# Optimization experiments

Hardware: AMD Instinct MI355X
Metric: run time of the kernel (lower is better)

Reference implementation:

```python
import jax, jax.numpy as jnp
from jax import lax

D_MODEL = 2048
BATCH = 2
SEQ = 4096
DEPTH = 2
DEC_BATCH = 8
DEC_SEQ = 8
PAST_LEN = 16384
PAGE_SIZE = 128

D_A = D_MODEL // 2
DH_A = 128
H_A = D_A // DH_A
D_B = D_MODEL - D_A
DH_B = 64
H_B = D_B // DH_B
LORA_W = 96
LORA_A = 96
LORA_G = 256
B_COLS = 3 * D_B + LORA_W + LORA_A + LORA_G
SPLIT_B = [D_B, 2 * D_B, 3 * D_B, 3 * D_B + LORA_W, 3 * D_B + LORA_W + LORA_A]
IN_COLS = 3 * D_A + B_COLS
POOL_WINDOWS = (2, 4, 8, 16)
N_POOL_GROUPS = len(POOL_WINDOWS)
G_POOL = D_MODEL // N_POOL_GROUPS
POOL_BUF = max(POOL_WINDOWS) - 1
D_FF = 4 * D_MODEL
N_AB = (DEPTH + 1) // 2
N_C = DEPTH // 2
Q_BLOCK = 128
EPS_RMS = 1e-6
EPS_LNX = 64e-5


def rms_norm(x, g):
    xf = x.astype(jnp.float32)
    y = xf * lax.rsqrt(jnp.mean(xf * xf, axis=-1, keepdims=True) + EPS_RMS)
    return (y * g.astype(jnp.float32)).astype(x.dtype)


def adaln(c, w_ada, b_ada):
    mod = jax.nn.silu(c) @ w_ada + b_ada
    return jnp.split(mod[:, None, :], 6, axis=-1)


def modulate(x, g, shift, scale):
    return rms_norm(x, g) * (1 + scale) + shift


def stick_breaking(q, q_pos, k, v, k_pos, bias):
    z = (jnp.einsum('bqhd,bkhd->bhqk', q, k).astype(jnp.float32) * (DH_A ** -0.5)
         + bias.astype(jnp.float32)[None, :, None, None])
    mask = k_pos[None, :] < q_pos[:, None]
    neg = jnp.where(mask, jax.nn.log_sigmoid(-z), 0.0)
    after = lax.cumsum(neg, axis=3, reverse=True) - neg
    w = jnp.where(mask, jnp.exp(jax.nn.log_sigmoid(z) + after), 0.0)
    return jnp.einsum('bhqk,bkhd->bqhd', w.astype(v.dtype), v)


def stick_breaking_prompt(q, k, v, bias):
    Bt, S = q.shape[:2]
    nb = S // Q_BLOCK
    pos = jnp.arange(S, dtype=jnp.int32)
    qb = q.reshape(Bt, nb, Q_BLOCK, H_A, DH_A).transpose(1, 0, 2, 3, 4)
    qpos = pos.reshape(nb, Q_BLOCK)
    out = lax.map(lambda blk: stick_breaking(blk[0], blk[1], k, v, pos, bias), (qb, qpos))
    return out.transpose(1, 0, 2, 3, 4).reshape(Bt, S, H_A, DH_A)


def make_attend(past, bias):
    if past is None:
        return lambda q, k, v: stick_breaking_prompt(q, k, v, bias)
    k_past, v_past = past

    def attend(q, k, v):
        n_past, T = k_past.shape[1], q.shape[1]
        kf = jnp.concatenate([k_past, k], axis=1)
        vf = jnp.concatenate([v_past, v], axis=1)
        q_pos = n_past + jnp.arange(T, dtype=jnp.int32)
        k_pos = jnp.arange(n_past + T, dtype=jnp.int32)
        return stick_breaking(q, q_pos, kf, vf, k_pos, bias)
    return attend


def rwkv7_scan(r, decay, k, v, kk, a, s0):
    def step(S, inp):
        r_t, w_t, k_t, v_t, kk_t, a_t = inp
        sa = jnp.einsum('bhvk,bhk->bhv', S, -kk_t)
        S = (S * w_t[:, :, None, :] + sa[..., None] * (kk_t * a_t)[:, :, None, :]
             + v_t[..., None] * k_t[:, :, None, :])
        return S, jnp.einsum('bhvk,bhk->bhv', S, r_t)
    xs = tuple(jnp.swapaxes(t, 0, 1) for t in (r, decay, k, v, kk, a))
    S, y = lax.scan(step, s0, xs)
    return jnp.swapaxes(y, 0, 1), S


def rwkv7_branch(pb, pb_prev, s0, W, i):
    Bt, T, _ = pb.shape
    f32 = jnp.float32
    heads = lambda t: t.reshape(Bt, T, H_B, DH_B)
    z = pb + W['mu_shift'][i] * (jnp.concatenate([pb_prev, pb[:, :-1]], axis=1) - pb)
    zr, zk, zv, zw, za, zg = jnp.split(z, SPLIT_B, axis=-1)
    w_log = -jax.nn.softplus(-(W['w0'][i] + jnp.tanh(zw) @ W['w_up'][i])) - 0.5
    decay = jnp.exp(-jnp.exp(w_log.astype(f32)))
    a = jax.nn.sigmoid(W['a0'][i] + za @ W['a_up'][i])
    g = jax.nn.sigmoid(zg) @ W['g_up'][i]
    kk = heads((zk * W['k_k'][i]).astype(f32))
    kk = kk * lax.rsqrt(jnp.sum(kk * kk, axis=-1, keepdims=True) + 1e-12)
    k = zk * (1 + (a - 1) * W['k_a'][i])
    r4, k4, v4, a4 = [heads(t.astype(f32)) for t in (zr, k, zv, a)]
    y, s_new = rwkv7_scan(r4, heads(decay), k4, v4, kk, a4, s0.astype(f32))
    mean = jnp.mean(y, axis=-1, keepdims=True)
    var = jnp.mean(jnp.square(y - mean), axis=-1, keepdims=True)
    y = ((y - mean) * lax.rsqrt(var + EPS_LNX)).reshape(Bt, T, D_B) * W['lnx_g'][i] + W['lnx_b'][i]
    bonus = jnp.sum(r4 * k4 * W['r_k'][i], axis=-1, keepdims=True) * v4
    y = y + bonus.reshape(Bt, T, D_B)
    return (y * g).astype(pb.dtype), s_new


def ab_mixer(h, attend, shift_prev, s0, W, i):
    Bt, T, _ = h.shape
    p = h @ W['w_in'][i]
    q = p[..., :D_A].reshape(Bt, T, H_A, DH_A)
    k = p[..., D_A:2 * D_A].reshape(Bt, T, H_A, DH_A)
    v = p[..., 2 * D_A:3 * D_A].reshape(Bt, T, H_A, DH_A)
    o_a = attend(q, k, v).reshape(Bt, T, D_A)
    pb = p[..., 3 * D_A:]
    o_b, s_new = rwkv7_branch(pb, shift_prev[:, None, :], s0, W, i)
    out = jnp.concatenate([o_a, o_b.astype(o_a.dtype)], axis=-1) @ W['w_out'][i]
    return out, k, v, pb[:, -1], s_new


def pool_mixer(ext, n_prev, pos0, w_pool, pool_scale):
    Bt, L, _ = ext.shape
    T = L - n_prev
    xf = ext.astype(jnp.float32)
    csum = jnp.concatenate([jnp.zeros_like(xf[:, :1]), jnp.cumsum(xf, axis=1)], axis=1)
    t_ext = jnp.arange(n_prev, L, dtype=jnp.int32)
    pos = pos0 + jnp.arange(T, dtype=jnp.int32)
    cur = xf[:, n_prev:]
    groups = []
    for gi, wlen in enumerate(POOL_WINDOWS):
        sl = slice(gi * G_POOL, (gi + 1) * G_POOL)
        lo = jnp.maximum(t_ext + 1 - wlen, 0)
        win = csum[:, t_ext + 1, sl] - csum[:, lo, sl]
        cnt = jnp.minimum(wlen, pos + 1).astype(jnp.float32)
        groups.append(win / cnt[None, :, None] - cur[..., sl])
    m = jnp.stack(groups, axis=2)
    y = jnp.einsum('btgc,gcd->btgd', m, w_pool.astype(jnp.float32)).reshape(Bt, T, D_MODEL)
    return (y * pool_scale).astype(ext.dtype)


def mlp(h, w1, w2):
    return jnp.square(jax.nn.relu(h @ w1)) @ w2


def trunk(x, c, pos0, past_kv, shift0, wkv0, pool0, W):
    ks, vs, wkvs, shifts, pools = [], [], [], [], []
    for l in range(DEPTH):
        mod = adaln(c, W['w_ada'][l], W['b_ada'][l])
        g = W['norm_g'][l]
        h = modulate(x, g[0], mod[0], mod[1])
        if l % 2 == 0:
            i = l // 2
            attend = make_attend(None if past_kv is None else past_kv[i], W['sb_bias'][i])
            out, k_new, v_new, sh, s_new = ab_mixer(h, attend, shift0[i], wkv0[i], W, i)
            ks.append(k_new)
            vs.append(v_new)
            shifts.append(sh)
            wkvs.append(s_new)
        else:
            j = l // 2
            ext = jnp.concatenate([pool0[j].astype(h.dtype), h], axis=1)
            out = pool_mixer(ext, pool0[j].shape[1], pos0, W['w_pool'][j], W['pool_scale'][j])
            pools.append(ext[:, -POOL_BUF:])
        x = x + mod[2] * rms_norm(out, g[1])
        h = modulate(x, g[2], mod[3], mod[4])
        x = x + mod[5] * rms_norm(mlp(h, W['w_mlp1'][l], W['w_mlp2'][l]), g[3])
    return (x, jnp.stack(ks, axis=1), jnp.stack(vs, axis=1), jnp.stack(wkvs, axis=0),
            jnp.stack(shifts, axis=0), jnp.stack(pools, axis=0))


def setup_inputs(seed: int = 0) -> dict:
    key = jax.random.key(seed)
    keys = iter(jax.random.split(key, 48))
    f32 = jnp.float32
    nrm = lambda shape, s: jax.random.normal(next(keys), shape, f32) * s
    n_pages = PAST_LEN // PAGE_SIZE
    n_used = DEC_BATCH * n_pages
    n_pool = n_used + (n_used + 3) // 4
    perm = jax.random.permutation(next(keys), n_pool)
    page_table = perm[:n_used].reshape(DEC_BATCH, n_pages).astype(jnp.int32)
    return {
        'x_prompt': nrm((BATCH, SEQ, D_MODEL), 1.0),
        'x_sample': nrm((DEC_BATCH, DEC_SEQ, D_MODEL), 1.0),
        'cache_k': nrm((n_pool, N_AB, PAGE_SIZE, H_A, DH_A), 1.0),
        'cache_v': nrm((n_pool, N_AB, PAGE_SIZE, H_A, DH_A), 1.0),
        'page_table': page_table,
        'state_wkv': nrm((N_AB, DEC_BATCH, H_B, DH_B, DH_B), 1.0),
        'state_shift': nrm((N_AB, DEC_BATCH, B_COLS), 1.0),
        'state_pool': nrm((N_C, DEC_BATCH, POOL_BUF, D_MODEL), 1.0),
        'c_prompt': nrm((BATCH, D_MODEL), 1.0),
        'c_sample': nrm((DEC_BATCH, D_MODEL), 1.0),
        'w_ada': nrm((DEPTH, D_MODEL, 6 * D_MODEL), 0.5 * D_MODEL ** -0.5),
        'b_ada': nrm((DEPTH, 6 * D_MODEL), 0.01),
        'norm_g': 1.0 + nrm((DEPTH, 4, D_MODEL), 0.05),
        'w_in': nrm((N_AB, D_MODEL, IN_COLS), D_MODEL ** -0.5),
        'w_out': nrm((N_AB, D_MODEL, D_MODEL), D_MODEL ** -0.5),
        'sb_bias': -6.0 + nrm((N_AB, H_A), 0.5),
        'mu_shift': jax.random.uniform(next(keys), (N_AB, B_COLS), f32),
        'w0': -1.0 + nrm((N_AB, D_B), 0.5),
        'w_up': nrm((N_AB, LORA_W, D_B), 0.1 * LORA_W ** -0.5),
        'a0': nrm((N_AB, D_B), 0.1),
        'a_up': nrm((N_AB, LORA_A, D_B), 0.1 * LORA_A ** -0.5),
        'g_up': nrm((N_AB, LORA_G, D_B), LORA_G ** -0.5),
        'k_k': 0.85 + nrm((N_AB, D_B), 0.05),
        'k_a': 1.0 + nrm((N_AB, D_B), 0.05),
        'r_k': nrm((N_AB, H_B, DH_B), 0.1),
        'lnx_g': 1.0 + nrm((N_AB, D_B), 0.05),
        'lnx_b': nrm((N_AB, D_B), 0.01),
        'w_pool': nrm((N_C, N_POOL_GROUPS, G_POOL, G_POOL), G_POOL ** -0.5),
        'pool_scale': 1.0 + nrm((N_C, D_MODEL), 0.1),
        'w_mlp1': nrm((DEPTH, D_MODEL, D_FF), D_MODEL ** -0.5),
        'w_mlp2': nrm((DEPTH, D_FF, D_MODEL), D_FF ** -0.5),
    }


def reference(x_prompt, x_sample, cache_k, cache_v, page_table, state_wkv, state_shift, state_pool,
              c_prompt, c_sample, w_ada, b_ada, norm_g, w_in, w_out, sb_bias, mu_shift, w0, w_up, a0,
              a_up, g_up, k_k, k_a, r_k, lnx_g, lnx_b, w_pool, pool_scale, w_mlp1, w_mlp2):
    W = {'w_ada': w_ada, 'b_ada': b_ada, 'norm_g': norm_g, 'w_in': w_in, 'w_out': w_out,
         'sb_bias': sb_bias, 'mu_shift': mu_shift, 'w0': w0, 'w_up': w_up, 'a0': a0, 'a_up': a_up,
         'g_up': g_up, 'k_k': k_k, 'k_a': k_a, 'r_k': r_k, 'lnx_g': lnx_g, 'lnx_b': lnx_b,
         'w_pool': w_pool, 'pool_scale': pool_scale, 'w_mlp1': w_mlp1, 'w_mlp2': w_mlp2}
    bp, bs = x_prompt.shape[0], x_sample.shape[0]
    shift0 = jnp.zeros((N_AB, bp, B_COLS), x_prompt.dtype)
    wkv0 = jnp.zeros((N_AB, bp, H_B, DH_B, DH_B), jnp.float32)
    pool0 = jnp.zeros((N_C, bp, 0, D_MODEL), x_prompt.dtype)
    y_prompt, k_p, v_p, wkv_p, sh_p, pool_p = trunk(x_prompt, c_prompt, 0, None, shift0, wkv0, pool0, W)
    past_len = page_table.shape[1] * PAGE_SIZE
    past_kv = [(cache_k[page_table, i].reshape(bs, past_len, H_A, DH_A),
                cache_v[page_table, i].reshape(bs, past_len, H_A, DH_A)) for i in range(N_AB)]
    y_sample, k_s, v_s, wkv_s, sh_s, pool_s = trunk(x_sample, c_sample, past_len, past_kv,
                                                    state_shift, state_wkv, state_pool, W)
    return (y_prompt, y_sample, k_p, v_p, k_s, v_s, wkv_p, wkv_s, sh_p, sh_s, pool_p, pool_s)
```

## Files before the change

### kernel.hip

```cpp
#include <hip/hip_runtime.h>
#include <cstdio>
#include <cstdint>
namespace pg8 {
#define PG8_LAS __attribute__((address_space(3)))
typedef unsigned short bf16_t;
typedef short bf16x8 __attribute__((ext_vector_type(8)));
typedef float f32x4 __attribute__((ext_vector_type(4)));
typedef unsigned u32x4 __attribute__((ext_vector_type(4)));
constexpr int BM = 256, BK = 64, HALF = 128, HTB = HALF * BK * 2  , STAGE_BYTES = 8 * HTB, NXCD = 8, WGM = 8;

__host__ __device__ __forceinline__ int lds_byte(int r, int c) { const int st = (r >> 4) * 2 + (c >> 5), rr = r & 15, cc = c & 31, ob = rr * 64 + cc * 2; return st * 1024 + (ob ^ (((ob >> 9) & 1) << 5)); }
__host__ __device__ __forceinline__ void stage_rc(int b, int& R, int& C) { const int st = b / 1024, sb = b % 1024, swz = sb ^ (((sb >> 9) & 1) << 5); R = (st >> 1) * 16 + swz / 64; C = (st & 1) * 32 + (swz % 64) / 2; }
__host__ __device__ __forceinline__ int perm32(int rho) { const int n = rho >> 4, i = rho & 15; return 8 * (i >> 2) + 4 * n + (i & 3); }

struct Unit { int pm, pn, kc; };
struct Gemm { const bf16_t* A; const bf16_t* Bt; int M, N, K, lda, ldb; };

struct StaticOrder {
    int nM, nN, nwg, G, c;
    __host__ __device__ void init(int M, int N, int G_, int c_) { nM = M / BM; nN = N / BM; nwg = nM * nN; G = G_; c = c_; }
    __host__ __device__ bool next(int i, Unit& u) const {
        const long L = (long)i * G + c; if (L >= nwg) return false;
        int wgid = (int)L; { const int q = nwg / NXCD, r = nwg % NXCD, xcd = wgid % NXCD, off = wgid / NXCD; wgid = (xcd < r ? xcd * (q + 1) : r * (q + 1) + (xcd - r) * q) + off; }
        const int nig = WGM * nN, gid = wgid / nig, fm = gid * WGM, gsz = (nM - fm) < WGM ? (nM - fm) : WGM;
// ... 386 lines not shown
            asm volatile("s_waitcnt vmcnt(0)" ::: "memory");
        }
    }
    __syncthreads();
}


struct Ctx {
    LAS unsigned char* lds; int tid, lane, wave, vcu, G;
    __device__ __forceinline__ const float* in(int i) const { return ((const float* const __attribute__((address_space(4)))*)__builtin_amdgcn_kernarg_segment_ptr())[i]; }
    __device__ __forceinline__ float* outp() const { return ((float* const __attribute__((address_space(4)))*)__builtin_amdgcn_kernarg_segment_ptr())[N_IN]; }
    __device__ __forceinline__ unsigned char* wsp() const { return ((unsigned char* const __attribute__((address_space(4)))*)__builtin_amdgcn_kernarg_segment_ptr())[N_IN + 1]; }
};
template <int CTRL> __device__ __forceinline__ float dpp_f(float x) { return __builtin_bit_cast(float, __builtin_amdgcn_mov_dpp(__builtin_bit_cast(int, x), CTRL, 0xf, 0xf, true)); }
#define readlane_f(x, l) __builtin_bit_cast(float, __builtin_amdgcn_readlane(__builtin_bit_cast(int, (float)(x)), (l)))
__device__ __forceinline__ float wave_sum(float v) {
    v += dpp_f<0xB1>(v); v += dpp_f<0x4E>(v); v += dpp_f<0x141>(v); v += dpp_f<0x140>(v);
    auto s = __builtin_amdgcn_permlane16_swap(__float_as_uint(v), __float_as_uint(v), false, false);
    v = __uint_as_float(s[0]) + __uint_as_float(s[1]);
    auto t = __builtin_amdgcn_permlane32_swap(__float_as_uint(v), __float_as_uint(v), false, false);
    return __uint_as_float(t[0]) + __uint_as_float(t[1]);
}
__device__ __forceinline__ float sigmoidf_(float x) { return 1.f / (1.f + __expf(-x)); }
__device__ __forceinline__ float softplusf_(float x) { return fmaxf(x, 0.f) + log1pf(__expf(-fabsf(x))); }
__device__ __forceinline__ int mod_row(int r) { return r < NPR ? (r >> 12) : 2 + ((r - NPR) >> 3); }
#define WSP(T, off) ((T*)(F.wsp() + (off)))

struct CvtItem { const float* W; bf16* WT; int ldw, ldt, k0, n0; };
__device__ __forceinline__ void item_load(float (&tv)[32], const CvtItem& d, int lane) {
#pragma unroll
    for (int i = 0; i < 32; ++i) tv[i] = __builtin_nontemporal_load(d.W + (size_t)(d.k0 + 2 * i + (lane >> 5)) * d.ldw + d.n0 + (lane & 31));
}
__device__ __forceinline__ void item_store(const float (&tv)[32], const CvtItem& d, LAS float* scr, int lane) {
#pragma unroll
    for (int i = 0; i < 32; ++i) scr[(2 * i + (lane >> 5)) * 33 + (lane & 31)] = tv[i];
    LDS_WAIT(); asm volatile("" ::: "memory");
    const int c = lane & 7;
#pragma unroll
    for (int j = 0; j < 4; ++j) { const int n = (lane >> 3) + 8 * j; const LAS float* s = scr + (8 * c) * 33 + n;
        u32x4 o; o.x = cvt_pk_bf16(s[0 * 33], s[1 * 33]); o.y = cvt_pk_bf16(s[2 * 33], s[3 * 33]); o.z = cvt_pk_bf16(s[4 * 33], s[5 * 33]); o.w = cvt_pk_bf16(s[6 * 33], s[7 * 33]);
        *(GAS u32x4*)(d.WT + (size_t)(d.n0 + n) * d.ldt + d.k0 + 8 * c) = o; }
    LDS_WAIT(); asm volatile("" ::: "memory");
}
constexpr int IT_IN = 32 * 206, IT_OUT = 32 * 64, IT_W1 = 32 * 256, IT_W2 = 128 * 64, IT_PL = 8 * 16, NIT_ALL = IT_IN + IT_OUT + 2 * IT_W1 + 2 * IT_W2 + 4 * IT_PL;
__device__ __forceinline__ CvtItem item_decode(Ctx& F, int it) {
    int r = it; CvtItem d; int N;
    if (r < IT_IN) { d.W = F.in(I_WIN); d.WT = WSP(bf16, WS_WIN); N = INCOLS; d.ldt = DM; }
    else if ((r -= IT_IN) < IT_OUT) { d.W = F.in(I_WOUT); d.WT = WSP(bf16, WS_WOUT); N = DM; d.ldt = DM; }
    else if ((r -= IT_OUT) < 2 * IT_W1) { const int l = r / IT_W1; r -= l * IT_W1; d.W = F.in(I_W1) + (size_t)l * DM * DFF; d.WT = WSP(bf16, WS_W1) + (size_t)l * DFF * DM; N = DFF; d.ldt = DM; }
    else if ((r -= 2 * IT_W1) < 2 * IT_W2) { const int l = r / IT_W2; r -= l * IT_W2; d.W = F.in(I_W2) + (size_t)l * DFF * DM; d.WT = WSP(bf16, WS_W2) + (size_t)l * DM * DFF; N = DM; d.ldt = DFF; }
    else { r -= 2 * IT_W2; const int g = r / IT_PL; r -= g * IT_PL; d.W = F.in(I_WPOOL) + (size_t)g * 512 * 512; d.WT = WSP(bf16, WS_WPOOL) + (size_t)(g * 512) * DM + g * 512; N = 512; d.ldt = DM; }
    const int nblk = N / 32, kb = r / nblk, nb = r - kb * nblk;
    d.ldw = N; d.k0 = 64 * kb; d.n0 = 32 * nb; return d;
}
__device__ __forceinline__ void convert_run(Ctx& F, int first, int stride, int lim, LAS float* scr) {
    int it = first; if (it >= lim) return;
    float ta[32], tb[32]; CvtItem da = item_decode(F, it), db = da; item_load(ta, da, F.lane);
    for (;;) {
        const int i2 = it + stride; const bool h2 = i2 < lim; if (h2) { db = item_decode(F, i2); item_load(tb, db, F.lane); }
        item_store(ta, da, scr, F.lane); if (!h2) break;
        const int i3 = i2 + stride; const bool h3 = i3 < lim; if (h3) { da = item_decode(F, i3); item_load(ta, da, F.lane); }
        item_store(tb, db, scr, F.lane); if (!h3) break;
        it = i3; }
}
constexpr int NCVT = 40, N_HIDE = 24000;
__device__ __forceinline__ void phase_prologue(Ctx& F) {
    LAS float* scr = (LAS float*)(F.lds + F.wave * 16384);
    const int gw = F.vcu * NWAVES + F.wave, NGW = F.G * NWAVES;
    convert_run(F, gw, NGW, IT_IN, scr);
    if (F.G > NCVT + 8) convert_run(F, IT_IN + N_HIDE + gw, NGW, NIT_ALL, scr); else convert_run(F, IT_IN + gw, NGW, NIT_ALL, scr);
    for (int i = F.vcu * NTHR + F.tid; i < 3072 * 64; i += F.G * NTHR) {
        const int kc = i / 3072, n = i - kc * 3072, reg = n >> 10, nn = n & 1023;
        float v[8];
        if (reg == 0) {
#pragma unroll
            for (int j = 0; j < 8; ++j) { const int k = 8 * kc + j; v[j] = (k < 96) ? F.in(I_WUP)[(size_t)k * 1024 + nn] : 0.f; } }
        else if (reg == 1) {
#pragma unroll
            for (int j = 0; j < 8; ++j) { const int k = 8 * kc + j - 96; v[j] = (k >= 0 && k < 96) ? F.in(I_AUP)[(size_t)k * 1024 + nn] : 0.f; } }
        else {
#pragma unroll
            for (int j = 0; j < 8; ++j) { const int k = 8 * kc + j - 192; v[j] = (k >= 0 && k < 256) ? F.in(I_GUP)[(size_t)k * 1024 + nn] : 0.f; } }
        u32x4 o; o.x = cvt_pk_bf16(v[0], v[1]); o.y = cvt_pk_bf16(v[2], v[3]); o.z = cvt_pk_bf16(v[4], v[5]); o.w = cvt_pk_bf16(v[6], v[7]);
        *(GAS u32x4*)(WSP(bf16, WS_LWT) + (size_t)n * 512 + 8 * kc) = o;
    }
    __syncthreads();
    LAS float* sc = (LAS float*)F.lds;
    LAS float* part = (LAS float*)(F.lds + 81920);
    for (int i = F.tid; i < NMR * DM; i += NTHR) { const int r = i >> 11, k = i & 2047; const float c = r < 2 ? F.in(I_CP)[r * DM + k] : F.in(I_CS)[(r - 2) * DM + k]; sc[i] = c / (1.f + __expf(-c)); }
    __syncthreads();
    float* MOD = WSP(float, WS_MOD);
    float* MODP = WSP(float, WS_G);
    for (int u = F.vcu; u < 512; u += F.G) {
        const bool whole = u < 256; const int task = whole ? u : 256 + ((u - 256) >> 1), kh = whole ? 0 : (u - 256) & 1, klen = whole ? 256 : 128;
        const int l = task / 192, cb = (task - l * 192) * 64;
        const float* W = F.in(I_WADA) + (size_t)l * DM * 12288 + cb + F.lane;
        float acc[NMR];
#pragma unroll
        for (int r = 0; r < NMR; ++r) acc[r] = 0.f;
        const int kbeg = kh * 1024 + F.wave * klen;
        for (int k = kbeg; k < kbeg + klen; k += 16) {
            float wv[16];
#pragma unroll
            for (int j = 0; j < 16; ++j) wv[j] = __builtin_nontemporal_load(W + (size_t)(k + j) * 12288);
#pragma unroll
            for (int j = 0; j < 16; j += 4)
#pragma unroll
                for (int r = 0; r < NMR; ++r) { const f32x4 s = *(const LAS f32x4*)(sc + r * DM + k + j); acc[r] += (s.x * wv[j] + s.y * wv[j + 1]) + (s.z * wv[j + 2] + s.w * wv[j + 3]); }
        }
#pragma unroll
        for (int r = 0; r < NMR; ++r) part[(F.wave * NMR + r) * 64 + F.lane] = acc[r];
        __syncthreads();
        for (int i = F.tid; i < NMR * 64; i += NTHR) { const int r = i >> 6, c = i & 63; float s = 0.f;
#pragma unroll
            for (int w = 0; w < NWAVES; ++w) s += part[(w * NMR + r) * 64 + c];
            if (kh == 0) s += F.in(I_BADA)[l * 12288 + cb + c];
            if (whole) MOD[(size_t)(l * NMR + r) * 12288 + cb + c] = s; else MODP[((size_t)kh * NMR + r) * 8192 + (cb - 4096) + c] = s; }
        __syncthreads();
    }
}

struct Row { f32x4 v[8]; };
__device__ __forceinline__ void row_load(Row& R, const float* p, int lane) {
#pragma unroll
    for (int j = 0; j < 8; ++j) R.v[j] = *(const GAS f32x4*)(p + j * 256 + lane * 4);
}
__device__ __forceinline__ void row_load_bf16(Row& R, const bf16* p, int lane) {
#pragma unroll
    for (int j = 0; j < 8; ++j) { const u32x2 w = *(const GAS u32x2*)(p + j * 256 + lane * 4);
        R.v[j] = (f32x4){__uint_as_float(w.x << 16), __uint_as_float(w.x & 0xffff0000u), __uint_as_float(w.y << 16), __uint_as_float(w.y & 0xffff0000u)}; }
}
__device__ __forceinline__ float row_sumsq(const Row& R) { float s = 0.f;
#pragma unroll
    for (int j = 0; j < 8; ++j) s += (R.v[j].x * R.v[j].x + R.v[j].y * R.v[j].y) + (R.v[j].z * R.v[j].z + R.v[j].w * R.v[j].w);
    return wave_sum(s); }
__device__ __forceinline__ const float* x_in_row(Ctx& F, int r) { return r < NPR ? F.in(I_XP) + (size_t)r * DM : F.in(I_XS) + (size_t)(r - NPR) * DM; }
__device__ __forceinline__ void row_modulate(Row& H, const Row& X, float rstd, const float* g, const float* shift, const float* scale, int lane) {
#pragma unroll
    for (int j = 0; j < 8; ++j) { const int c = j * 256 + lane * 4; const f32x4 gg = *(const GAS f32x4*)(g + c), sh = *(const GAS f32x4*)(shift + c), sc = *(const GAS f32x4*)(scale + c);
        H.v[j] = X.v[j] * rstd * gg * (sc + 1.f) + sh; }
}
__device__ __forceinline__ void row_store_bf16(const Row& H, bf16* p, int lane) {
#pragma unroll
    for (int j = 0; j < 8; ++j) { u32x2 w; w.x = cvt_pk_bf16(H.v[j].x, H.v[j].y); w.y = cvt_pk_bf16(H.v[j].z, H.v[j].w); *(GAS u32x2*)(p + j * 256 + lane * 4) = w; }
}
__device__ __forceinline__ void row_store_f32(const Row& H, float* p, int lane) {
#pragma unroll
    for (int j = 0; j < 8; ++j) *(GAS f32x4*)(p + j * 256 + lane * 4) = H.v[j];
}
__device__ __forceinline__ void row_store_f32_nt(const Row& H, float* p, int lane) {
#pragma unroll
    for (int j = 0; j < 8; ++j) __builtin_nontemporal_store(H.v[j], (GAS f32x4*)(p + j * 256 + lane * 4));
}
__device__ __forceinline__ void phase_mod0(Ctx& F) {
    const int gw = F.vcu * NWAVES + F.wave, NGW = F.G * NWAVES; const float* MOD = WSP(float, WS_MOD); bf16* Hb = WSP(bf16, WS_H);
    for (int r = gw; r < NTOK; r += NGW) {
        Row X, H; row_load(X, x_in_row(F, r), F.lane);
        const float rstd = rsqrtf(row_sumsq(X) * (1.f / DM) + EPS_RMS);
        const float* m = MOD + (size_t)(0 * NMR + mod_row(r)) * 12288;
        row_modulate(H, X, rstd, F.in(I_NG) + 0 * DM, m + 0 * DM, m + 1 * DM, F.lane);
        row_store_bf16(H, Hb + (size_t)r * DM, F.lane);
    }
}
__device__ __forceinline__ void row_residual(Row& X, const Row& O, const float* ga, const float* gate, int lane) {
    const float rstd = rsqrtf(row_sumsq(O) * (1.f / DM) + EPS_RMS);
#pragma unroll
    for (int j = 0; j < 8; ++j) { const int c = j * 256 + lane * 4; const f32x4 gg = *(const GAS f32x4*)(ga + c), gt = *(const GAS f32x4*)(gate + c); X.v[j] = X.v[j] + gt * (O.v[j] * rstd * gg); }
}
template <int NK> __device__ __forceinline__ void row_load_out(Ctx& F, Row& O, int r, int lane) {
    if (r < NPR) { const bf16* op = WSP(bf16, WS_OUT) + (size_t)r * DM;
#pragma unroll
        for (int j = 0; j < 8; ++j) { const u32x2 w = *(const GAS u32x2*)(op + j * 256 + lane * 4);
            O.v[j] = (f32x4){__uint_as_float(w.x << 16), __uint_as_float(w.x & 0xffff0000u), __uint_as_float(w.y << 16), __uint_as_float(w.y & 0xffff0000u)}; }
        return; }
    const float* pp = WSP(float, WS_PART) + (size_t)(r - NPR) * DM;
    row_load(O, pp, lane);
    for (int kc = 1; kc < NK; ++kc) { Row T; row_load(T, pp + (size_t)kc * 64 * DM, lane);
#pragma unroll
        for (int j = 0; j < 8; ++j) O.v[j] += T.v[j]; }
}
__device__ __forceinline__ f32x4 ld_bf4(const bf16* p) { const u32x2 w = *(const GAS u32x2*)p; return (f32x4){__uint_as_float(w.x << 16), __uint_as_float(w.x & 0xffff0000u), __uint_as_float(w.y << 16), __uint_as_float(w.y & 0xffff0000u)}; }
__device__ __forceinline__ void row_load_pool(Ctx& F, Row& O, int r, int lane) {
    if (r < NPR) { const int t = r & (SEQ - 1); const bf16* op = WSP(bf16, WS_OUT) + (size_t)r * DM + lane * 4;
#pragma unroll
        for (int j8 = 0; j8 < 8; ++j8) { constexpr int dummy = 0; (void)dummy; const int wlen = 2 << (j8 >> 1), n = (t + 1) < wlen ? (t + 1) : wlen;
            const f32x4 cur = ld_bf4(op + j8 * 256); f32x4 sum = cur;
            for (int j = 1; j < n; ++j) sum += ld_bf4(op + j8 * 256 - (size_t)j * DM);
            O.v[j8] = sum * (1.f / (float)n) - cur; }
    } else { const int rs = r - NPR, b = rs >> 3, t = rs & 7; const float* pp = WSP(float, WS_PART) + lane * 4;
#pragma unroll
        for (int j8 = 0; j8 < 8; ++j8) { const int wlen = 2 << (j8 >> 1); f32x4 cur = {0.f, 0.f, 0.f, 0.f}, sum = {0.f, 0.f, 0.f, 0.f};
            for (int j = 0; j < wlen; ++j) { const int tj = t - j, pr = tj >= 0 ? rs - j : 64 + b * PBUF + PBUF + tj;
                const f32x4 g = *(const GAS f32x4*)(pp + (size_t)pr * DM + j8 * 256) + *(const GAS f32x4*)(pp + (size_t)(256 + pr) * DM + j8 * 256);
                sum += g; if (j == 0) cur = g; }
            O.v[j8] = sum * (1.f / (float)wlen) - cur; }
    }
}
template <int L> __device__ __forceinline__ void phase_postmix(Ctx& F) {
    const int gw = F.vcu * NWAVES + F.wave, NGW = F.G * NWAVES; const float* MOD = WSP(float, WS_MOD); bf16* Hb = WSP(bf16, WS_H); bf16* XR = WSP(bf16, WS_XR);
    const float* ng = F.in(I_NG) + (size_t)L * 4 * DM;
    for (int r = gw; r < NTOK; r += NGW) {
        Row X, O, H; if (L == 0) row_load(X, x_in_row(F, r), F.lane); else row_load_bf16(X, XR + (size_t)r * DM, F.lane); if (L == 0) row_load_out<8>(F, O, r, F.lane); else row_load_pool(F, O, r, F.lane);
        const float* m = MOD + (size_t)(L * NMR + mod_row(r)) * 12288;
        row_residual(X, O, ng + 1 * DM, m + 2 * DM, F.lane);
        row_store_bf16(X, XR + (size_t)r * DM, F.lane);
        const float rstd = rsqrtf(row_sumsq(X) * (1.f / DM) + EPS_RMS);
        row_modulate(H, X, rstd, ng + 2 * DM, m + 3 * DM, m + 4 * DM, F.lane);
        row_store_bf16(H, Hb + (size_t)r * DM, F.lane);
    }
}
template <int L> __device__ __forceinline__ void phase_postmlp(Ctx& F) {
    const int gw = F.vcu * NWAVES + F.wave, NGW = F.G * NWAVES; const float* MOD = WSP(float, WS_MOD); bf16* XR = WSP(bf16, WS_XR);
    const float* ng = F.in(I_NG) + (size_t)L * 4 * DM;
    for (int r = gw; r < NTOK; r += NGW) {
        Row X, O; row_load_bf16(X, XR + (size_t)r * DM, F.lane); row_load_out<32>(F, O, r, F.lane);
        const float* m = MOD + (size_t)(L * NMR + mod_row(r)) * 12288;
        row_residual(X, O, ng + 3 * DM, m + 5 * DM, F.lane);
        if (L == 0) {
            row_store_bf16(X, XR + (size_t)r * DM, F.lane);
            Row H; const float rstd = rsqrtf(row_sumsq(X) * (1.f / DM) + EPS_RMS);
            const float* m1 = MOD + (size_t)(1 * NMR + mod_row(r)) * 12288;
            row_modulate(H, X, rstd, F.in(I_NG) + (size_t)4 * DM, m1 + 0 * DM, m1 + 1 * DM, F.lane);
            row_store_bf16(H, WSP(bf16, WS_H) + (size_t)r * DM, F.lane);
            if (r < NPR) { const int t = r & (SEQ - 1); if (t >= SEQ - PBUF) row_store_f32(H, F.outp() + O_PLP + ((size_t)(r >> 12) * PBUF + (t - (SEQ - PBUF))) * DM, F.lane); }
            else { const int rs = r - NPR; row_store_f32(H, F.outp() + O_PLS + ((size_t)(rs >> 3) * PBUF + 7 + (rs & 7)) * DM, F.lane); }
        } else {
            float* y = r < NPR ? F.outp() + O_YP + (size_t)r * DM : F.outp() + O_YS + (size_t)(r - NPR) * DM;
            row_store_f32_nt(X, y, F.lane);
        }
    }
    if (L == 0) {
        const float* SP = F.in(I_SPOOL); bf16* Hb = WSP(bf16, WS_H);
        for (int i = F.vcu * NTHR + F.tid; i < DBAT * PBUF * 512; i += F.G * NTHR) { const int c4 = (i & 511) * 4, bi = i >> 9, b = bi / PBUF, k = bi - b * PBUF;
            const f32x4 v = *(const GAS f32x4*)(SP + (size_t)bi * DM + c4); u32x2 w; w.x = cvt_pk_bf16(v.x, v.y); w.y = cvt_pk_bf16(v.z, v.w);
            *(GAS u32x2*)(Hb + (size_t)(NTOK + bi) * DM + c4) = w;
            if (k >= 8) *(GAS f32x4*)(F.outp() + O_PLS + ((size_t)b * PBUF + (k - 8)) * DM + c4) = v; }
    }
}

__device__ __forceinline__ void phase_kv_prep(Ctx& F) {
    { const float* MODP = WSP(float, WS_G); float* MOD = WSP(float, WS_MOD);
      for (int i = F.vcu * NTHR + F.tid; i < NMR * 8192; i += F.G * NTHR) { const int r = i >> 13, c = i & 8191; MOD[(size_t)(1 * NMR + r) * 12288 + 4096 + c] = MODP[(size_t)r * 8192 + c] + MODP[((size_t)NMR + r) * 8192 + c]; } }
    const float* P = WSP(float, WS_P);
    for (int i = F.vcu * NTHR + F.tid; i < (NBATCH + DBAT) * BCOLS; i += F.G * NTHR) {
        const int b = i / BCOLS, c = i - b * BCOLS; const int r = b < NBATCH ? b * SEQ + SEQ - 1 : NPR + (b - NBATCH) * DSEQ + DSEQ - 1;
        F.outp()[(b < NBATCH ? O_SHP + (size_t)b * BCOLS : O_SHS + (size_t)(b - NBATCH) * BCOLS) + c] = (b < NBATCH && c < 3072) ? ldbf(WSP(bf16, WS_PBH) + (size_t)r * 3072 + c) : P[(size_t)r * PBLD + c];
    }
    { const int gw = F.vcu * NWAVES + F.wave, NGW = F.G * NWAVES; const float* mu = F.in(I_MU); bf16* LA = WSP(bf16, WS_LA);
      for (int r = gw; r < NTOK; r += NGW) {
        const float* pb = P + (size_t)r * PBLD; const float* prev; bool hp;
        if (r < NPR) { const int t = r & (SEQ - 1); hp = t > 0; prev = pb - PBLD; }
        else { const int rs = r - NPR, b = rs >> 3, t = rs & 7; hp = true; prev = t > 0 ? pb - PBLD : F.in(I_SSH) + (size_t)b * BCOLS; }
        float v[8];
        { const int c0 = 3072 + F.lane * 8; const bool act = F.lane < 56; const f32x4 z4 = {0.f, 0.f, 0.f, 0.f};
          f32x4 pa = z4, pc = z4, qa = z4, qc = z4, ma = z4, mc = z4;
          if (act) { pa = *(const GAS f32x4*)(pb + c0); pc = *(const GAS f32x4*)(pb + c0 + 4); ma = *(const GAS f32x4*)(mu + c0); mc = *(const GAS f32x4*)(mu + c0 + 4);
                     if (hp) { qa = *(const GAS f32x4*)(prev + c0); qc = *(const GAS f32x4*)(prev + c0 + 4); } }
          const f32x4 za = pa + ma * (qa - pa), zc = pc + mc * (qc - pc);
          const float kz = F.lane < 12 ? 2.f : 1.f;
#pragma unroll
          for (int j = 0; j < 8; ++j) { const float z = j < 4 ? za[j & 3] : zc[j & 3]; const float sg = 1.f / (1.f + __expf(-kz * z));
              v[j] = !act ? 0.f : (F.lane < 12 ? 2.f * sg - 1.f : (F.lane < 24 ? z : sg)); } }
        u32x4 o; o.x = cvt_pk_bf16(v[0], v[1]); o.y = cvt_pk_bf16(v[2], v[3]); o.z = cvt_pk_bf16(v[4], v[5]); o.w = cvt_pk_bf16(v[6], v[7]);
        *(GAS u32x4*)(LA + (size_t)r * 512 + F.lane * 8) = o;
      } }
}
__device__ __forceinline__ void phase_rwkv_prep(Ctx& F) {
    const float* P = WSP(float, WS_P); const float* LWO = WSP(float, WS_LWO);
    const int gw = F.vcu * NWAVES + F.wave, NGW = F.G * NWAVES;
    float* RWV = WSP(float, WS_RWV); float* SCL = WSP(float, WS_SCL);
    const float* mu = F.in(I_MU);
    for (int u = gw; u < NSM * 4; u += NGW) {
        const int r = NPR + (u >> 2), hq = u & 3;
        const float* pb = P + (size_t)r * PBLD; const float* prev; const bool hp = true;
        { const int rs = r - NPR, b = rs >> 3, t = rs & 7; prev = t > 0 ? pb - PBLD : F.in(I_SSH) + (size_t)b * BCOLS; }
        const float* lw = LWO + (size_t)r * 3072;
        float pr[4], pk[4], pv[4], qr_[4], qk[4], qv[4], lwl[4], lal[4], lgl[4];
#pragma unroll
        for (int i = 0; i < 4; ++i) { const int col = (hq * 4 + i) * 64 + F.lane;
            pr[i] = pb[col]; pk[i] = pb[1024 + col]; pv[i] = pb[2048 + col];
            qr_[i] = hp ? prev[col] : 0.f; qk[i] = hp ? prev[1024 + col] : 0.f; qv[i] = hp ? prev[2048 + col] : 0.f;
            lwl[i] = lw[col]; lal[i] = lw[1024 + col]; lgl[i] = lw[2048 + col]; }
#pragma unroll
        for (int i = 0; i < 4; ++i) { const int h = hq * 4 + i, col = h * 64 + F.lane;
            const float zr = pr[i] + mu[col] * (qr_[i] - pr[i]), zk = pk[i] + mu[1024 + col] * (qk[i] - pk[i]), zv = pv[i] + mu[2048 + col] * (qv[i] - pv[i]);
            const float wl = F.in(I_W0)[col] + lwl[i], al = F.in(I_A0)[col] + lal[i], gl = lgl[i];
            const float wlog = -softplusf_(-wl) - 0.5f, decay = __expf(-__expf(wlog));
            const float a = sigmoidf_(al);
            const float kkr = zk * F.in(I_KK)[col], kk = kkr * rsqrtf(wave_sum(kkr * kkr) + 1e-12f);
            const float k = zk * (1.f + (a - 1.f) * F.in(I_KA)[col]);
            const float bb = kk * a;
            const float bonus = wave_sum(zr * k * F.in(I_RK)[col]), beta = wave_sum(bb * zr), kappa = wave_sum(k * zr);
            float* base = RWV + ((size_t)r * HB + h) * 512;
            base[F.lane] = decay; base[64 + F.lane] = kk; base[128 + F.lane] = bb; base[192 + F.lane] = k; base[256 + F.lane] = zr; base[320 + F.lane] = zv; base[384 + F.lane] = decay * zr;
            if (F.lane == 0) { float* s_ = SCL + ((size_t)r * HB + h) * 4; s_[0] = beta; s_[1] = kappa; s_[2] = bonus; s_[3] = 0.f; }
        }
    }
}

namespace sba {
typedef short bf16x8 __attribute__((ext_vector_type(8)));
typedef short s16x4 __attribute__((ext_vector_type(4)));
typedef float f32x16 __attribute__((ext_vector_type(16)));
constexpr int SHM = 16384, LDQ = 1024;
#define SB_KSWZ(row, colB) ((row) * 256 + ((colB) ^ (((row) & 7) << 4)))
#define SB_SBAR() __builtin_amdgcn_sched_barrier(0)
__device__ __forceinline__ int v_st(int k, int c) { const int kk = (k & ~0xC) | ((k & 4) << 1) | ((k & 8) >> 1); return ((kk >> 3) * 4 + (c >> 5)) * 512 + ((kk & 7) * 32 + (c & 31)) * 2; }
__device__ __forceinline__ int v_rd_base(int lane) { return ((lane & 3) << 3) | (((lane >> 2) & 3) << 6) | (((lane >> 4) & 1) << 5) | (((lane >> 5) & 1) << 8); }
__device__ __forceinline__ int crow(int r, int hi) { return (r & 3) + 8 * (r >> 2) + 4 * hi; }
__device__ __forceinline__ void qkt(f32x16& p0, f32x16& p1, const char* Kt, int r32, int hi, const bf16x8* qr) {
    p0 = f32x16{}; p1 = f32x16{};
    const char* kb[4];
#pragma unroll
    for (int dd = 0; dd < 4; ++dd) kb[dd] = Kt + SB_KSWZ(r32, (dd * 16 + hi * 8) * 2);
#pragma unroll
    for (int d0 = 0; d0 < 8; ++d0) { const char* a = kb[d0 & 3] + (d0 >> 2) * 128;
        const bf16x8 b0 = *reinterpret_cast<const bf16x8*>(a);
        const bf16x8 b1 = *reinterpret_cast<const bf16x8*>(a + 32 * 256);
        p0 = __builtin_amdgcn_mfma_f32_32x32x16_bf16(b0, qr[d0], p0, 0, 0, 0);
        p1 = __builtin_amdgcn_mfma_f32_32x32x16_bf16(b1, qr[d0], p1, 0, 0, 0); }
}
__device__ __forceinline__ void pv_tile(f32x16* o, int vb0, bf16x8 pa0, bf16x8 pa1, bf16x8 pa2, bf16x8 pa3) {
#define SB_TRRD(dst, off) asm volatile("ds_read_b64_tr_b16 %0, %1 offset:%2" : "=&v"(dst) : "v"(vb0), "i"(off) : "memory")
#define SB_PV_D0(d0) do { s16x4 l0, l1, l2, l3, h0, h1, h2, h3; constexpr int b_ = (d0) * 512; \
        SB_TRRD(l0, b_); SB_TRRD(h0, b_ + 2048); SB_TRRD(l1, b_ + 4096); SB_TRRD(h1, b_ + 6144); SB_TRRD(l2, b_ + 8192); SB_TRRD(h2, b_ + 10240); SB_TRRD(l3, b_ + 12288); SB_TRRD(h3, b_ + 14336); \
        asm volatile("s_waitcnt lgkmcnt(0)" ::: "memory"); SB_SBAR(); \
        o[d0] = __builtin_amdgcn_mfma_f32_32x32x16_bf16(pa0, (bf16x8){l0[0], l0[1], l0[2], l0[3], h0[0], h0[1], h0[2], h0[3]}, o[d0], 0, 0, 0); \
        o[d0] = __builtin_amdgcn_mfma_f32_32x32x16_bf16(pa1, (bf16x8){l1[0], l1[1], l1[2], l1[3], h1[0], h1[1], h1[2], h1[3]}, o[d0], 0, 0, 0); \
        o[d0] = __builtin_amdgcn_mfma_f32_32x32x16_bf16(pa2, (bf16x8){l2[0], l2[1], l2[2], l2[3], h2[0], h2[1], h2[2], h2[3]}, o[d0], 0, 0, 0); \
        o[d0] = __builtin_amdgcn_mfma_f32_32x32x16_bf16(pa3, (bf16x8){l3[0], l3[1], l3[2], l3[3], h3[0], h3[1], h3[2], h3[3]}, o[d0], 0, 0, 0); } while (0)
    SB_PV_D0(0); SB_PV_D0(1); SB_PV_D0(2); SB_PV_D0(3);
#undef SB_PV_D0
#undef SB_TRRD
}
__device__ __forceinline__ float swap_other(float x, int hi) {
    auto rr = __builtin_amdgcn_permlane32_swap(__float_as_uint(x), __float_as_uint(x), false, false);
    return __uint_as_float(hi ? rr[0] : rr[1]);
}
template <bool MASK> __device__ __forceinline__ void sb_weights(f32x16& p0, f32x16& p1, float& carry, float C2, float b2, int dq, int hi) {
    float T[8];
#pragma unroll
    for (int g = 0; g < 8; ++g) {
        float iv[4], be[4];
#pragma unroll
        for (int k = 0; k < 4; ++k) { const int r = (g & 3) * 4 + k; const float s = g < 4 ? p0[r] : p1[r];
            const float z2 = fminf(fmaf(s, C2, b2), 64.f), e = __builtin_amdgcn_exp2f(z2), i_ = __builtin_amdgcn_rcpf(1.f + e); float b_ = e * i_, ii = i_;
            if (MASK) { const int c = (r & 3) + 8 * (r >> 2) + (g < 4 ? 0 : 32); const bool vis = c < dq; ii = vis ? ii : 1.f; b_ = vis ? b_ : 0.f; }
            iv[k] = ii; be[k] = b_; }
        const float ex2 = iv[3], ex1 = iv[2] * iv[3], ex0 = iv[1] * ex1; T[g] = iv[0] * ex0;
        const float w0 = be[0] * ex0, w1 = be[1] * ex1, w2 = be[2] * ex2, w3 = be[3];
        if (g < 4) { p0[(g & 3) * 4 + 0] = w0; p0[(g & 3) * 4 + 1] = w1; p0[(g & 3) * 4 + 2] = w2; p0[(g & 3) * 4 + 3] = w3; }
        else { p1[(g & 3) * 4 + 0] = w0; p1[(g & 3) * 4 + 1] = w1; p1[(g & 3) * 4 + 2] = w2; p1[(g & 3) * 4 + 3] = w3; }
    }
    float suf = carry;
#pragma unroll
    for (int g = 7; g >= 0; --g) {
        const float To = swap_other(T[g], hi);
        const float E = hi ? suf : suf * To;
#pragma unroll
        for (int k = 0; k < 4; ++k) { if (g < 4) p0[(g & 3) * 4 + k] *= E; else p1[(g & 3) * 4 + k] *= E; }
        suf = suf * (T[g] * To);
    }
    carry = suf;
}
__device__ __forceinline__ void pack_p(const f32x16& p0, const f32x16& p1, bf16x8& pa0, bf16x8& pa1, bf16x8& pa2, bf16x8& pa3) {
#define SB_PK4(P, B_, OUT) do { unsigned a0 = cvt_pk_bf16(P[B_ + 0], P[B_ + 1]), a1 = cvt_pk_bf16(P[B_ + 2], P[B_ + 3]); \
        unsigned b0 = cvt_pk_bf16(P[B_ + 4], P[B_ + 5]), b1 = cvt_pk_bf16(P[B_ + 6], P[B_ + 7]); \
        auto r0 = __builtin_amdgcn_permlane32_swap(a0, b0, false, false); auto r1 = __builtin_amdgcn_permlane32_swap(a1, b1, false, false); \
        u32x4 w = {r0[0], r1[0], r0[1], r1[1]}; OUT = *reinterpret_cast<bf16x8*>(&w); } while (0)
    SB_PK4(p0, 0, pa0); SB_PK4(p0, 8, pa1); SB_PK4(p1, 0, pa2); SB_PK4(p1, 8, pa3);
#undef SB_PK4
}
__device__ __forceinline__ void attn_half(Ctx& F, int bh, int x, int half) {
    const int tid = F.tid, wid = F.wave, lane = F.lane, r32 = lane & 31, hi = lane >> 5, b = bh >> 3, h = bh & 7;
    const bf16* Qg = WSP(bf16, WS_QB) + (size_t)(b * SEQ + 256 * x) * LDQ + h * 128;
    const bf16* Kg = WSP(bf16, WS_KB) + (size_t)(b * SEQ) * LDQ + h * 128; const bf16* Vg = WSP(bf16, WS_VB) + (size_t)(b * SEQ) * LDQ + h * 128;
    const int NT = 4 * (x + 1), t_hi = half == 0 ? NT : NT / 2, t_lo = half == 0 ? NT / 2 : 0;
    const int qlo = 256 * x + 32 * wid, qpos = qlo + r32;
    char* V_lds = (char*)F.lds; char* K_lds = (char*)F.lds + 2 * SHM;
    bf16x8 qr[8];
#pragma unroll
    for (int d0 = 0; d0 < 8; ++d0) qr[d0] = *reinterpret_cast<const bf16x8*>(Qg + (size_t)(wid * 32 + r32) * LDQ + d0 * 16 + hi * 8);
    const int sr = tid >> 4, sc = (tid & 15) * 8, vst0 = v_st(sr, sc), vst1 = v_st(32 + sr, sc), kws = SB_KSWZ(sr, sc * 2);
// ... 816 lines not shown
```

Baseline: 2.191 ms.

## Stage per-row adaLN params in LDS and prefetch next row in row phases

Row-wise norm/modulation phases now premultiply the norm gains with the adaLN scale and gate vectors and stage them in LDS once per workgroup, in three parameter sets: two prompt batches and one sample row. Each wave software-pipelines its loop, loading the next row as packed bf16 or f32 while it computes the current one. Sample rows are split off and handled by the first 8 workgroups after the prompt loop. This cuts redundant global parameter loads and hides row load latency, at the cost of an extra barrier, more registers, and a fixed assumption that there are 64 sample rows.

Measured after the change: 2.169 ms. About the same (-1.0%).

```diff
diff --git a/kernel.hip b/kernel.hip
--- a/kernel.hip
+++ b/kernel.hip
@@ -562,15 +562,57 @@
 #pragma unroll
     for (int j = 0; j < 8; ++j) __builtin_nontemporal_store(H.v[j], (GAS f32x4*)(p + j * 256 + lane * 4));
 }
+struct RowB { u32x2 w[8]; };
+__device__ __forceinline__ void rowb_load(RowB& R, const bf16* p, int lane) {
+#pragma unroll
+    for (int j = 0; j < 8; ++j) R.w[j] = *(const GAS u32x2*)(p + j * 256 + lane * 4);
+}
+__device__ __forceinline__ void rowb_cvt(Row& R, const RowB& B) {
+#pragma unroll
+    for (int j = 0; j < 8; ++j) R.v[j] = (f32x4){__uint_as_float(B.w[j].x << 16), __uint_as_float(B.w[j].x & 0xffff0000u), __uint_as_float(B.w[j].y << 16), __uint_as_float(B.w[j].y & 0xffff0000u)};
+}
+constexpr int PSET_FLOATS = 3 * DM;
+static_assert(NSM == 64 && 3 * PSET_FLOATS * 4 <= RING_BYTES, "row phases: 8 workgroups x 8 waves take the sample rows; three parameter sets in LDS");
+template <int KIND, int L> __device__ __forceinline__ void stage_row_params(Ctx& F) {
+    const float* MOD = WSP(float, WS_MOD); const float* ng = F.in(I_NG) + (size_t)L * 4 * DM;
+    const int nset = F.vcu < 8 ? 3 : 2;
+#define RP_LD4(p) (*(const GAS f32x4*)(p))
+    for (int i = F.tid; i < nset * (DM / 4); i += NTHR) {
+        const int s = i >> 9, c = (i & 511) * 4, mr = s < 2 ? s : 2 + F.vcu;
+        const float* m = MOD + (size_t)(L * NMR + mr) * 12288;
+        f32x4 v0 = {0.f, 0.f, 0.f, 0.f}, v1 = v0, v2 = v0;
+        if (KIND == 0) { v1 = RP_LD4(ng + c) * (RP_LD4(m + DM + c) + 1.f); v2 = RP_LD4(m + c); }
+        else if (KIND == 1) { v0 = RP_LD4(m + 2 * DM + c) * RP_LD4(ng + DM + c); v1 = RP_LD4(ng + 2 * DM + c) * (RP_LD4(m + 4 * DM + c) + 1.f); v2 = RP_LD4(m + 3 * DM + c); }
+        else { v0 = RP_LD4(m + 5 * DM + c) * RP_LD4(ng + 3 * DM + c);
+               if (KIND == 2) { const float* m1 = MOD + (size_t)(1 * NMR + mr) * 12288; v1 = RP_LD4(F.in(I_NG) + (size_t)4 * DM + c) * (RP_LD4(m1 + DM + c) + 1.f); v2 = RP_LD4(m1 + c); } }
+        LAS float* d = (LAS float*)F.lds + s * PSET_FLOATS + c;
+        *(LAS f32x4*)d = v0; *(LAS f32x4*)(d + DM) = v1; *(LAS f32x4*)(d + 2 * DM) = v2;
+    }
+#undef RP_LD4
+    __syncthreads();
+}
+__device__ __forceinline__ const LAS float* row_pset(Ctx& F, int r) { return (const LAS float*)F.lds + (r < NPR ? (r >> 12) : 2) * PSET_FLOATS; }
+__device__ __forceinline__ void row_residual_l(Row& X, const Row& O, const LAS float* ps, int lane) {
+    const float rstd = rsqrtf(row_sumsq(O) * (1.f / DM) + EPS_RMS);
+#pragma unroll
+    for (int j = 0; j < 8; ++j) { const f32x4 gt = *(const LAS f32x4*)(ps + j * 256 + lane * 4); X.v[j] = X.v[j] + gt * (O.v[j] * rstd); }
+}
+__device__ __forceinline__ void row_modulate_l(Row& H, const Row& X, const LAS float* ps, int lane) {
+    const float rstd = rsqrtf(row_sumsq(X) * (1.f / DM) + EPS_RMS);
+#pragma unroll
+    for (int j = 0; j < 8; ++j) { const int c = j * 256 + lane * 4; const f32x4 a = *(const LAS f32x4*)(ps + DM + c), sh = *(const LAS f32x4*)(ps + 2 * DM + c); H.v[j] = X.v[j] * rstd * a + sh; }
+}
 __device__ __forceinline__ void phase_mod0(Ctx& F) {
-    const int gw = F.vcu * NWAVES + F.wave, NGW = F.G * NWAVES; const float* MOD = WSP(float, WS_MOD); bf16* Hb = WSP(bf16, WS_H);
-    for (int r = gw; r < NTOK; r += NGW) {
-        Row X, H; row_load(X, x_in_row(F, r), F.lane);
-        const float rstd = rsqrtf(row_sumsq(X) * (1.f / DM) + EPS_RMS);
-        const float* m = MOD + (size_t)(0 * NMR + mod_row(r)) * 12288;
-        row_modulate(H, X, rstd, F.in(I_NG) + 0 * DM, m + 0 * DM, m + 1 * DM, F.lane);
+    stage_row_params<0, 0>(F);
+    const int gw = F.vcu * NWAVES + F.wave, NGW = F.G * NWAVES, samp = F.vcu < 8 ? NPR + F.vcu * 8 + F.wave : NTOK; bf16* Hb = WSP(bf16, WS_H);
+    Row Xn; row_load(Xn, x_in_row(F, gw), F.lane);
+    for (int r = gw; r < NPR; r += NGW) {
+        Row X = Xn, H; const int rn = r + NGW, rp = rn < NPR ? rn : (samp < NTOK ? samp : r);
+        row_load(Xn, x_in_row(F, rp), F.lane);
+        row_modulate_l(H, X, row_pset(F, r), F.lane);
         row_store_bf16(H, Hb + (size_t)r * DM, F.lane);
     }
+    if (samp < NTOK) { Row H; row_modulate_l(H, Xn, row_pset(F, samp), F.lane); row_store_bf16(H, Hb + (size_t)samp * DM, F.lane); }
 }
 __device__ __forceinline__ void row_residual(Row& X, const Row& O, const float* ga, const float* gate, int lane) {
     const float rstd = rsqrtf(row_sumsq(O) * (1.f / DM) + EPS_RMS);
@@ -607,38 +649,54 @@
     }
 }
 template <int L> __device__ __forceinline__ void phase_postmix(Ctx& F) {
-    const int gw = F.vcu * NWAVES + F.wave, NGW = F.G * NWAVES; const float* MOD = WSP(float, WS_MOD); bf16* Hb = WSP(bf16, WS_H); bf16* XR = WSP(bf16, WS_XR);
-    const float* ng = F.in(I_NG) + (size_t)L * 4 * DM;
-    for (int r = gw; r < NTOK; r += NGW) {
-        Row X, O, H; if (L == 0) row_load(X, x_in_row(F, r), F.lane); else row_load_bf16(X, XR + (size_t)r * DM, F.lane); if (L == 0) row_load_out<8>(F, O, r, F.lane); else row_load_pool(F, O, r, F.lane);
-        const float* m = MOD + (size_t)(L * NMR + mod_row(r)) * 12288;
-        row_residual(X, O, ng + 1 * DM, m + 2 * DM, F.lane);
+    stage_row_params<1, L>(F);
+    const int gw = F.vcu * NWAVES + F.wave, NGW = F.G * NWAVES, samp = F.vcu < 8 ? NPR + F.vcu * 8 + F.wave : NTOK;
+    bf16* Hb = WSP(bf16, WS_H); bf16* XR = WSP(bf16, WS_XR); const bf16* OUTb = WSP(bf16, WS_OUT);
+    Row Xf; RowB Xb, Ob;
+    if (L == 0) { row_load(Xf, x_in_row(F, gw), F.lane); rowb_load(Ob, OUTb + (size_t)gw * DM, F.lane); } else rowb_load(Xb, XR + (size_t)gw * DM, F.lane);
+    for (int r = gw; r < NPR; r += NGW) {
+        Row X, O, H; const int rn = r + NGW, rp = rn < NPR ? rn : (samp < NTOK ? samp : r), ro = rn < NPR ? rn : r;
+        if (L == 0) { X = Xf; rowb_cvt(O, Ob); row_load(Xf, x_in_row(F, rp), F.lane); rowb_load(Ob, OUTb + (size_t)ro * DM, F.lane); }
+        else { rowb_cvt(X, Xb); rowb_load(Xb, XR + (size_t)rp * DM, F.lane); row_load_pool(F, O, r, F.lane); }
+        const LAS float* ps = row_pset(F, r);
+        row_residual_l(X, O, ps, F.lane);
         row_store_bf16(X, XR + (size_t)r * DM, F.lane);
-        const float rstd = rsqrtf(row_sumsq(X) * (1.f / DM) + EPS_RMS);
-        row_modulate(H, X, rstd, ng + 2 * DM, m + 3 * DM, m + 4 * DM, F.lane);
+        row_modulate_l(H, X, ps, F.lane);
         row_store_bf16(H, Hb + (size_t)r * DM, F.lane);
     }
+    if (samp < NTOK) { Row X, O, H; if (L == 0) { X = Xf; row_load_out<8>(F, O, samp, F.lane); } else { rowb_cvt(X, Xb); row_load_pool(F, O, samp, F.lane); }
+        const LAS float* ps = row_pset(F, samp);
+        row_residual_l(X, O, ps, F.lane);
+        row_store_bf16(X, XR + (size_t)samp * DM, F.lane);
+        row_modulate_l(H, X, ps, F.lane);
+        row_store_bf16(H, Hb + (size_t)samp * DM, F.lane); }
 }
 template <int L> __device__ __forceinline__ void phase_postmlp(Ctx& F) {
-    const int gw = F.vcu * NWAVES + F.wave, NGW = F.G * NWAVES; const float* MOD = WSP(float, WS_MOD); bf16* XR = WSP(bf16, WS_XR);
-    const float* ng = F.in(I_NG) + (size_t)L * 4 * DM;
-    for (int r = gw; r < NTOK; r += NGW) {
-        Row X, O; row_load_bf16(X, XR + (size_t)r * DM, F.lane); row_load_out<32>(F, O, r, F.lane);
-        const float* m = MOD + (size_t)(L * NMR + mod_row(r)) * 12288;
-        row_residual(X, O, ng + 3 * DM, m + 5 * DM, F.lane);
+    stage_row_params<L == 0 ? 2 : 3, L>(F);
+    const int gw = F.vcu * NWAVES + F.wave, NGW = F.G * NWAVES, samp = F.vcu < 8 ? NPR + F.vcu * 8 + F.wave : NTOK;
+    bf16* XR = WSP(bf16, WS_XR); const bf16* OUTb = WSP(bf16, WS_OUT);
+    RowB Xb, Ob; rowb_load(Xb, XR + (size_t)gw * DM, F.lane); rowb_load(Ob, OUTb + (size_t)gw * DM, F.lane);
+    for (int r = gw; r < NPR; r += NGW) {
+        Row X, O; const int rn = r + NGW, rp = rn < NPR ? rn : (samp < NTOK ? samp : r), ro = rn < NPR ? rn : r;
+        rowb_cvt(X, Xb); rowb_cvt(O, Ob); rowb_load(Xb, XR + (size_t)rp * DM, F.lane); rowb_load(Ob, OUTb + (size_t)ro * DM, F.lane);
+        const LAS float* ps = row_pset(F, r);
+        row_residual_l(X, O, ps, F.lane);
         if (L == 0) {
             row_store_bf16(X, XR + (size_t)r * DM, F.lane);
-            Row H; const float rstd = rsqrtf(row_sumsq(X) * (1.f / DM) + EPS_RMS);
-            const float* m1 = MOD + (size_t)(1 * NMR + mod_row(r)) * 12288;
-            row_modulate(H, X, rstd, F.in(I_NG) + (size_t)4 * DM, m1 + 0 * DM, m1 + 1 * DM, F.lane);
+            Row H; row_modulate_l(H, X, ps, F.lane);
             row_store_bf16(H, WSP(bf16, WS_H) + (size_t)r * DM, F.lane);
-            if (r < NPR) { const int t = r & (SEQ - 1); if (t >= SEQ - PBUF) row_store_f32(H, F.outp() + O_PLP + ((size_t)(r >> 12) * PBUF + (t - (SEQ - PBUF))) * DM, F.lane); }
-            else { const int rs = r - NPR; row_store_f32(H, F.outp() + O_PLS + ((size_t)(rs >> 3) * PBUF + 7 + (rs & 7)) * DM, F.lane); }
-        } else {
-            float* y = r < NPR ? F.outp() + O_YP + (size_t)r * DM : F.outp() + O_YS + (size_t)(r - NPR) * DM;
-            row_store_f32_nt(X, y, F.lane);
-        }
-    }
+            const int t = r & (SEQ - 1); if (t >= SEQ - PBUF) row_store_f32(H, F.outp() + O_PLP + ((size_t)(r >> 12) * PBUF + (t - (SEQ - PBUF))) * DM, F.lane);
+        } else row_store_f32_nt(X, F.outp() + O_YP + (size_t)r * DM, F.lane);
+    }
+    if (samp < NTOK) { Row X, O; rowb_cvt(X, Xb); row_load_out<32>(F, O, samp, F.lane);
+        const LAS float* ps = row_pset(F, samp); const int rs = samp - NPR;
+        row_residual_l(X, O, ps, F.lane);
+        if (L == 0) {
+            row_store_bf16(X, XR + (size_t)samp * DM, F.lane);
+            Row H; row_modulate_l(H, X, ps, F.lane);
+            row_store_bf16(H, WSP(bf16, WS_H) + (size_t)samp * DM, F.lane);
+            row_store_f32(H, F.outp() + O_PLS + ((size_t)(rs >> 3) * PBUF + 7 + (rs & 7)) * DM, F.lane);
+        } else row_store_f32_nt(X, F.outp() + O_YS + (size_t)rs * DM, F.lane); }
     if (L == 0) {
         const float* SP = F.in(I_SPOOL); bf16* Hb = WSP(bf16, WS_H);
         for (int i = F.vcu * NTHR + F.tid; i < DBAT * PBUF * 512; i += F.G * NTHR) { const int c4 = (i & 511) * 4, bi = i >> 9, b = bi / PBUF, k = bi - b * PBUF;
```
